# Kernel tuning notes

Measured on AMD Instinct MI355X. Metric: run time of the kernel, lower is better.

Reference implementation:

```python
import jax, jax.numpy as jnp
from jax import lax

D_MODEL = 1024
BATCH = 8
SEQ = 2048
DEPTH = 2

GRID_W = 64
CTX_LEN = 256
Q_BLOCK = 128
ROPE_THETA = 10000.0
EPS = 1e-6

GQA_HEADS = 8
GQA_KV_HEADS = 2
GQA_GROUP = GQA_HEADS // GQA_KV_HEADS
GQA_HEAD_DIM = 64
GQA_SCALE = GQA_HEAD_DIM ** -0.5
MLA_HEADS = 8
MLA_Q_RANK = 384
MLA_KV_RANK = 256
MLA_NOPE_DIM = 64
MLA_ROPE_DIM = 32
MLA_V_DIM = 64
MLA_SCALE = (MLA_NOPE_DIM + MLA_ROPE_DIM) ** -0.5
MLA_UQ_WIDTH = MLA_HEADS * (MLA_NOPE_DIM + MLA_ROPE_DIM)
MLA_UKV_WIDTH = MLA_HEADS * (MLA_NOPE_DIM + MLA_V_DIM)
FOURIER_GROUPS = 4
FOURIER_GROUP_DIM = 128
FOURIER_WIDTH = FOURIER_GROUPS * FOURIER_GROUP_DIM
N_BRANCH = 3
FFN_HIDDEN = -(-8 * D_MODEL // (3 * 256)) * 256

IN_WIDTHS = (
    GQA_HEADS * GQA_HEAD_DIM,
    GQA_KV_HEADS * GQA_HEAD_DIM,
    GQA_KV_HEADS * GQA_HEAD_DIM,
    MLA_Q_RANK,
    MLA_KV_RANK,
    MLA_ROPE_DIM,
    FOURIER_WIDTH,
    N_BRANCH * D_MODEL,
)
IN_WIDTH = sum(IN_WIDTHS)


def rms_norm(x, g):
    xf = x.astype(jnp.float32)
    y = xf * lax.rsqrt(jnp.mean(xf * xf, axis=-1, keepdims=True) + EPS)
    return (y * g.astype(jnp.float32)).astype(x.dtype)


def modulate(x, g, shift, scale):
    return rms_norm(x, g) * (1 + scale) + shift


def split_in(p):
    idx, acc = [], 0
    for w in IN_WIDTHS[:-1]:
        acc += w
        idx.append(acc)
    return jnp.split(p, idx, axis=-1)


def axial_rope_tables(rows, dim):
    row_id = jnp.repeat(jnp.arange(rows), GRID_W)
    col_id = jnp.tile(jnp.arange(GRID_W), rows)
    half = dim // 2
    freqs = ROPE_THETA ** (-jnp.arange(0, half, 2, dtype=jnp.float32) / half)

    def axis_angles(pos):
        ang = pos.astype(jnp.float32)[:, None] * freqs[None, :]
        return jnp.concatenate([ang, ang], axis=-1)

    ang = jnp.concatenate([axis_angles(row_id), axis_angles(col_id)], axis=-1)
    return jnp.cos(ang), jnp.sin(ang)


def apply_rope(x, cos, sin):
    dim = x.shape[-1]
    q = dim // 4
    xr = x.reshape(*x.shape[:-1], 2, 2, q)
    rot = jnp.concatenate([-xr[..., 1:2, :], xr[..., 0:1, :]], axis=-2).reshape(x.shape)
    out = x.astype(jnp.float32) * cos[None, :, None, :] + rot.astype(jnp.float32) * sin[None, :, None, :]
    return out.astype(x.dtype)


def attend(q, k, v, scale):
    B, N = q.shape[:2]
    nb = N // Q_BLOCK
    qb = jnp.moveaxis(q.reshape(B, nb, Q_BLOCK, *q.shape[2:]), 1, 0)

    def one_block(qblk):
        s = jnp.einsum('bqkgd,bmkd->bkgqm', qblk, k, preferred_element_type=jnp.float32) * scale
        p = jax.nn.softmax(s, axis=-1).astype(v.dtype)
        return jnp.einsum('bkgqm,bmke->bqkge', p, v)

    o = lax.map(one_block, qb)
    o = jnp.moveaxis(o, 0, 1)
    return o.reshape(B, N, -1)


def gqa_queries(pq, g_q, rope):
    B, N, _ = pq.shape
    q = rms_norm(pq.reshape(B, N, GQA_HEADS, GQA_HEAD_DIM), g_q)
    if rope is not None:
        q = apply_rope(q, *rope)
    return q.reshape(B, N, GQA_KV_HEADS, GQA_GROUP, GQA_HEAD_DIM)


def gqa_keys_values(pk, pv, g_k, rope):
    B, N, _ = pk.shape
    k = rms_norm(pk.reshape(B, N, GQA_KV_HEADS, GQA_HEAD_DIM), g_k)
    if rope is not None:
        k = apply_rope(k, *rope)
    v = pv.reshape(B, N, GQA_KV_HEADS, GQA_HEAD_DIM)
    return k, v


def mla_queries(pcq, g_cq, w_uq, g_qn, g_qr, rope):
    B, N, _ = pcq.shape
    q = (rms_norm(pcq, g_cq) @ w_uq).reshape(B, N, MLA_HEADS, MLA_NOPE_DIM + MLA_ROPE_DIM)
    qn = rms_norm(q[..., :MLA_NOPE_DIM], g_qn)
    qr = rms_norm(q[..., MLA_NOPE_DIM:], g_qr)
    if rope is not None:
        qr = apply_rope(qr, *rope)
    return jnp.concatenate([qn, qr], axis=-1)[:, :, :, None, :]


def mla_keys_values(pckv, pkr, g_ckv, w_ukv, g_kn, g_kr, rope):
    B, N, _ = pckv.shape
    kv = (rms_norm(pckv, g_ckv) @ w_ukv).reshape(B, N, MLA_HEADS, MLA_NOPE_DIM + MLA_V_DIM)
    kn = rms_norm(kv[..., :MLA_NOPE_DIM], g_kn)
    v = kv[..., MLA_NOPE_DIM:]
    kr = rms_norm(pkr, g_kr)[:, :, None, :]
    if rope is not None:
        kr = apply_rope(kr, *rope)
    k = jnp.concatenate([kn, jnp.broadcast_to(kr, (B, N, MLA_HEADS, MLA_ROPE_DIM))], axis=-1)
    return k, v


def fourier_mix(pf):
    B, N, _ = pf.shape
    f = pf.astype(jnp.float32).reshape(B, N, FOURIER_GROUPS, FOURIER_GROUP_DIM)
    f = jnp.fft.fft2(f, axes=(1, 3), norm="ortho").real
    return f.reshape(B, N, FOURIER_WIDTH).astype(pf.dtype)


def merge_branches(ya, yb, yc, pg, b_gate, w_br_a, w_br_b, w_br_c, w_out):
    B, N, _ = pg.shape
    g = jax.nn.sigmoid((pg + b_gate).astype(jnp.float32)).astype(ya.dtype)
    g = g.reshape(B, N, N_BRANCH, D_MODEL)
    m = g[:, :, 0] * (ya @ w_br_a) + g[:, :, 1] * (yb @ w_br_b) + g[:, :, 2] * (yc @ w_br_c)
    return m @ w_out


def swiglu(h, w_in, w_out):
    gate, up = jnp.split(h @ w_in, 2, axis=-1)
    return (jax.nn.silu(gate) * up) @ w_out


def setup_inputs(seed: int = 0) -> dict:
    key = jax.random.key(seed)
    ks = jax.random.split(key, 32)
    L, D = DEPTH, D_MODEL
    f32 = jnp.float32

    def w(k, shape, fan_in, gain=1.0):
        return jax.random.normal(k, shape, f32) * (gain * fan_in ** -0.5)

    def gain(k, shape):
        return 1.0 + 0.1 * jax.random.normal(k, shape, f32)

    def bias(k, shape):
        return 0.01 * jax.random.normal(k, shape, f32)

    return {
        "x": jax.random.normal(ks[0], (BATCH, SEQ, D), f32),
        "c": jax.random.normal(ks[1], (BATCH, D), f32),
        "ctx": jax.random.normal(ks[2], (BATCH, CTX_LEN, D), f32),
        "c_ctx": jax.random.normal(ks[3], (D,), f32),
        "w_mod": w(ks[4], (L, D, 6 * D), D, 0.5),
        "b_mod": bias(ks[5], (L, 6 * D)),
        "g_norm1": gain(ks[6], (L, D)),
        "g_norm2": gain(ks[7], (L, D)),
        "w_in": w(ks[8], (L, D, IN_WIDTH), D),
        "g_q_gqa": gain(ks[9], (L, GQA_HEAD_DIM)),
        "g_k_gqa": gain(ks[10], (L, GQA_HEAD_DIM)),
        "g_cq": gain(ks[11], (L, MLA_Q_RANK)),
        "g_ckv": gain(ks[12], (L, MLA_KV_RANK)),
        "w_uq": w(ks[13], (L, MLA_Q_RANK, MLA_UQ_WIDTH), MLA_Q_RANK),
        "w_ukv": w(ks[14], (L, MLA_KV_RANK, MLA_UKV_WIDTH), MLA_KV_RANK),
        "g_q_nope": gain(ks[15], (L, MLA_NOPE_DIM)),
        "g_k_nope": gain(ks[16], (L, MLA_NOPE_DIM)),
        "g_q_rope": gain(ks[17], (L, MLA_ROPE_DIM)),
        "g_k_rope": gain(ks[18], (L, MLA_ROPE_DIM)),
        "b_gate": bias(ks[19], (L, N_BRANCH * D)),
        "w_br_a": w(ks[20], (L, GQA_HEADS * GQA_HEAD_DIM, D), GQA_HEADS * GQA_HEAD_DIM),
        "w_br_b": w(ks[21], (L, MLA_HEADS * MLA_V_DIM, D), MLA_HEADS * MLA_V_DIM),
        "w_br_c": w(ks[22], (L, FOURIER_WIDTH, D), FOURIER_WIDTH),
        "w_out": w(ks[23], (L, D, D), D),
        "w_ffn_in": w(ks[24], (L, D, 2 * FFN_HIDDEN), D),
        "w_ffn_out": w(ks[25], (L, FFN_HIDDEN, D), FFN_HIDDEN),
    }


def reference(x, c, ctx, c_ctx, w_mod, b_mod, g_norm1, g_norm2, w_in, g_q_gqa, g_k_gqa,
              g_cq, g_ckv, w_uq, w_ukv, g_q_nope, g_k_nope, g_q_rope, g_k_rope, b_gate,
              w_br_a, w_br_b, w_br_c, w_out, w_ffn_in, w_ffn_out):
    B, N, D = x.shape
    ROWS = N // GRID_W
    rope_a = axial_rope_tables(ROWS, GQA_HEAD_DIM)
    rope_b = axial_rope_tables(ROWS, MLA_ROPE_DIM)
    silu_c = jax.nn.silu(c)
    silu_cc = jax.nn.silu(c_ctx)
    xc = ctx

    for l in range(DEPTH):
        last = l == DEPTH - 1
        mod = (silu_c @ w_mod[l] + b_mod[l])[:, None, :]
        mod_c = (silu_cc @ w_mod[l] + b_mod[l])[None, None, :]
        sh1, sc1, gt1, sh2, sc2, gt2 = jnp.split(mod, 6, axis=-1)
        csh1, csc1, cgt1, csh2, csc2, cgt2 = jnp.split(mod_c, 6, axis=-1)

        h = modulate(x, g_norm1[l], sh1, sc1)
        hc = modulate(xc, g_norm1[l], csh1, csc1)
        p_q, p_k, p_v, p_cq, p_ckv, p_kr, p_f, p_g = split_in(h @ w_in[l])
        c_q, c_k, c_v, c_cq, c_ckv, c_kr, c_f, c_g = split_in(hc @ w_in[l])

        kc_a, vc_a = gqa_keys_values(c_k, c_v, g_k_gqa[l], None)
        kc_b, vc_b = mla_keys_values(c_ckv, c_kr, g_ckv[l], w_ukv[l], g_k_nope[l], g_k_rope[l], None)

        q_a = gqa_queries(p_q, g_q_gqa[l], rope_a)
        k_a, v_a = gqa_keys_values(p_k, p_v, g_k_gqa[l], rope_a)
        ya = attend(q_a, jnp.concatenate([kc_a, k_a], axis=1),
                    jnp.concatenate([vc_a, v_a], axis=1), GQA_SCALE)
        q_b = mla_queries(p_cq, g_cq[l], w_uq[l], g_q_nope[l], g_q_rope[l], rope_b)
        k_b, v_b = mla_keys_values(p_ckv, p_kr, g_ckv[l], w_ukv[l], g_k_nope[l], g_k_rope[l], rope_b)
        yb = attend(q_b, jnp.concatenate([kc_b, k_b], axis=1),
                    jnp.concatenate([vc_b, v_b], axis=1), MLA_SCALE)
        yc = fourier_mix(p_f)

        x_new = x + gt1 * merge_branches(ya, yb, yc, p_g, b_gate[l], w_br_a[l], w_br_b[l],
                                         w_br_c[l], w_out[l])
        x_new = x_new + gt2 * swiglu(modulate(x_new, g_norm2[l], sh2, sc2), w_ffn_in[l], w_ffn_out[l])

        if not last:
            qc_a = gqa_queries(c_q, g_q_gqa[l], None)
            yca = attend(qc_a, kc_a, vc_a, GQA_SCALE)
            qc_b = mla_queries(c_cq, g_cq[l], w_uq[l], g_q_nope[l], g_q_rope[l], None)
            ycb = attend(qc_b, kc_b, vc_b, MLA_SCALE)
            ycc = fourier_mix(c_f)
            xc = xc + cgt1 * merge_branches(yca, ycb, ycc, c_g, b_gate[l], w_br_a[l], w_br_b[l],
                                            w_br_c[l], w_out[l])
            xc = xc + cgt2 * swiglu(modulate(xc, g_norm2[l], csh2, csc2), w_ffn_in[l], w_ffn_out[l])

        x = x_new

    return x
```

## Files before the change

kernel.hip:

```cpp
#include <hip/hip_runtime.h>
#include <hip/hip_cooperative_groups.h>
#include <cstdint>
#include <cstdio>
namespace cg = cooperative_groups;

#ifndef MK_MULTI
#define MK_MULTI 0
#endif

#define LAS __attribute__((address_space(3)))
typedef unsigned short bf16;
typedef short bf16x8 __attribute__((ext_vector_type(8)));
typedef short s16x4 __attribute__((ext_vector_type(4)));
typedef float f32x2 __attribute__((ext_vector_type(2)));
typedef float f32x4 __attribute__((ext_vector_type(4)));
typedef float f32x16 __attribute__((ext_vector_type(16)));
typedef unsigned u32x2 __attribute__((ext_vector_type(2)));
typedef unsigned u32x4 __attribute__((ext_vector_type(4)));
typedef __bf16 bf16x2_t __attribute__((ext_vector_type(2)));

constexpr int DM = 1024, NB = 8, SEQ = 2048, CTX = 256, NKEY = CTX + SEQ;
constexpr int ML = NB * SEQ, MC = NB * CTX, MT = ML + MC;
constexpr int INW = 5024, NINP = 5120;
constexpr int FFH = 2816;
// ... 609 lines not shown
        float sacc = 0.f;
#pragma unroll
        for (int r = 0; r < 16; ++r) { p0[r] = __builtin_amdgcn_exp2f(p0[r] - mrun); p1[r] = __builtin_amdgcn_exp2f(p1[r] - mrun); sacc += p0[r] + p1[r]; }
        l_reg += sacc;
        u32x4 w0, w1, w2, w3;
        w0 = (u32x4){cvtpk(p0[0], p0[1]), cvtpk(p0[2], p0[3]), cvtpk(p0[4], p0[5]), cvtpk(p0[6], p0[7])};
        w1 = (u32x4){cvtpk(p0[8], p0[9]), cvtpk(p0[10], p0[11]), cvtpk(p0[12], p0[13]), cvtpk(p0[14], p0[15])};
        w2 = (u32x4){cvtpk(p1[0], p1[1]), cvtpk(p1[2], p1[3]), cvtpk(p1[4], p1[5]), cvtpk(p1[6], p1[7])};
        w3 = (u32x4){cvtpk(p1[8], p1[9]), cvtpk(p1[10], p1[11]), cvtpk(p1[12], p1[13]), cvtpk(p1[14], p1[15])};
        pv(o, vb0 + buf * VSLOT, __builtin_bit_cast(bf16x8, w0), __builtin_bit_cast(bf16x8, w1), __builtin_bit_cast(bf16x8, w2), __builtin_bit_cast(bf16x8, w3));
    }
#undef DMA_TILE
    { auto rr = __builtin_amdgcn_permlane32_swap(__float_as_uint(l_reg), __float_as_uint(l_reg), false, false); l_reg = __uint_as_float(rr[0]) + __uint_as_float(rr[1]); }
    if (hi == 0) wsf[32 + r32] = l_reg;
    asm volatile("s_waitcnt lgkmcnt(0)" ::: "memory");
    float rli[16];
#pragma unroll
    for (int r = 0; r < 16; ++r) rli[r] = __builtin_amdgcn_rcpf(wsf[32 + crow(r, hi)]);
    LAS bf16* stg = (LAS bf16*)(shm + L_OST) + wid * 2048;
#pragma unroll
    for (int r = 0; r < 16; ++r) { const int orow = crow(r, hi);
#pragma unroll
        for (int d0 = 0; d0 < 2; ++d0) stg[orow * 64 + d0 * 32 + r32] = (bf16)(cvtpk(o[d0][r] * rli[r], 0.f) & 0xffffu); }
    asm volatile("s_waitcnt lgkmcnt(0)" ::: "memory");
    bf16* Ow = O + (size_t)(wid * 32) * po;
#pragma unroll
    for (int i = 0; i < 4; ++i) { const int row = i * 8 + (lane >> 3), ch = lane & 7; const u32x4 v = *(const LAS u32x4*)(stg + row * 64 + ch * 8); *(u32x4*)(Ow + (size_t)row * po + ch * 8) = v; }
    asm volatile("s_waitcnt lgkmcnt(0)" ::: "memory");
    __syncthreads();
}
}


namespace att64 {
using att::crow;
constexpr int NSLOT = 3, SLOTB = 8192;
constexpr int LDS_K = 0, LDS_V = NSLOT * SLOTB, LDS_WS = 2 * NSLOT * SLOTB, LDS_OST = LDS_WS + NWAVES * 64 * 4, LDS_BYTES_ = LDS_OST + NWAVES * 4096;
#define SBAR() __builtin_amdgcn_sched_barrier(0)
__device__ __forceinline__ void glds16(const void* gsrc, unsigned lds_dst) { unsigned keep;
    asm volatile("s_mov_b32 %0, m0\n\ts_mov_b32 m0, %2\n\ts_nop 0\n\tglobal_load_lds_dwordx4 %1, off\n\ts_mov_b32 m0, %0" : "=&s"(keep) : "v"(gsrc), "s"(lds_dst) : "memory"); }
__device__ __forceinline__ float max3f(float a, float b, float c) { float r; asm("v_max3_f32 %0, %1, %2, %3" : "=v"(r) : "v"(a), "v"(b), "v"(c)); return r; }
__device__ __forceinline__ float max2f(float a, float b) { float r; asm("v_max_f32_e32 %0, %1, %2" : "=v"(r) : "v"(a), "v"(b)); return r; }
__device__ __forceinline__ float fadd_s(float a, float b) { float r; asm("v_add_f32_e32 %0, %1, %2" : "=v"(r) : "v"(a), "v"(b)); return r; }
__device__ __forceinline__ float fsub_s(float a, float b) { float r; asm("v_sub_f32_e32 %0, %1, %2" : "=v"(r) : "v"(a), "v"(b)); return r; }
#define WAIT_BAR(N) asm volatile("s_waitcnt vmcnt(" #N ") lgkmcnt(0)\n\ts_barrier" ::: "memory")
__device__ __forceinline__ void qkt(f32x16& p0, f32x16& p1, const char* Kslot, const bf16x8* qr, const f32x16& negm, int r32, int hi) {
    const char* kb = Kslot + hi * 1024 + r32 * 16;
#pragma unroll
    for (int d0 = 0; d0 < 4; ++d0) {
        const bf16x8 b0 = *reinterpret_cast<const bf16x8*>(kb + d0 * 2048);
        const bf16x8 b1 = *reinterpret_cast<const bf16x8*>(kb + d0 * 2048 + 512);
        if (d0 == 0) { p0 = __builtin_amdgcn_mfma_f32_32x32x16_bf16(b0, qr[0], negm, 0, 0, 0); p1 = __builtin_amdgcn_mfma_f32_32x32x16_bf16(b1, qr[0], negm, 0, 0, 0); }
        else { p0 = __builtin_amdgcn_mfma_f32_32x32x16_bf16(b0, qr[d0], p0, 0, 0, 0); p1 = __builtin_amdgcn_mfma_f32_32x32x16_bf16(b1, qr[d0], p1, 0, 0, 0); } }
}
typedef __attribute__((address_space(3))) const char* lds_cptr;
typedef short v4i16_t __attribute__((ext_vector_type(4)));
__device__ __forceinline__ void kload8(bf16x8* kf, lds_cptr kp) {
    kf[0] = *(const LAS bf16x8*)(kp);        kf[1] = *(const LAS bf16x8*)(kp + 512);
    kf[2] = *(const LAS bf16x8*)(kp + 2048); kf[3] = *(const LAS bf16x8*)(kp + 2560);
    kf[4] = *(const LAS bf16x8*)(kp + 4096); kf[5] = *(const LAS bf16x8*)(kp + 4608);
    kf[6] = *(const LAS bf16x8*)(kp + 6144); kf[7] = *(const LAS bf16x8*)(kp + 6656);
}
__device__ __forceinline__ void kload2(bf16x8* kf, lds_cptr kp, int j) { kf[2 * j] = *(const LAS bf16x8*)(kp + j * 2048); kf[2 * j + 1] = *(const LAS bf16x8*)(kp + j * 2048 + 512); }
__device__ __forceinline__ s16x4 vtr(lds_cptr p) { return __builtin_bit_cast(s16x4, __builtin_amdgcn_ds_read_tr16_b64_v4i16((LAS v4i16_t*)p)); }
__device__ __forceinline__ float rowmax(const f32x16& p0, const f32x16& p1) {
    float a = max3f(p0[0], p0[1], p1[0]), b = max3f(p0[2], p0[3], p1[1]); a = max3f(a, p1[2], p1[3]);
#pragma unroll
    for (int r = 4; r < 16; r += 4) { a = max3f(a, p0[r], p0[r + 1]); b = max3f(b, p0[r + 2], p0[r + 3]); a = max3f(a, p1[r], p1[r + 1]); b = max3f(b, p1[r + 2], p1[r + 3]); }
    const float m = max2f(a, b);
    auto rr = __builtin_amdgcn_permlane32_swap(__float_as_uint(m), __float_as_uint(m), false, false);
    return max2f(__uint_as_float(rr[0]), __uint_as_float(rr[1]));
}
template <int THRL>
__device__ __forceinline__ void attn_unit(const bf16* Q, int pq, const bf16* __restrict__ Kh, const bf16* __restrict__ Vh, int pkv, bf16* O, int po, int NT, char* shm) {
    int tid = threadIdx.x; asm volatile("" : "+v"(tid));
    const int lane = tid & 63, r32 = lane & 31, hi = lane >> 5; const int wid = __builtin_amdgcn_readfirstlane(tid >> 6);
    const bf16* Qw = Q + (size_t)(wid * 32) * pq;
    const unsigned lds0 = (unsigned)(uintptr_t)shm;
    float* wsf = (float*)(shm + LDS_WS) + wid * 64;
    const bf16* ksrc = Kh + (size_t)lane * pkv + wid * 8;
    const bf16* vsrc = Vh + (size_t)(16 * (wid & 3) + (lane >> 2)) * pkv + (wid >> 2) * 32 + (lane & 3) * 8;
    const unsigned kdst = lds0 + LDS_K + wid * 1024, vdst = lds0 + LDS_V + wid * 1024;
#define DMA_K(t, slot) glds16(ksrc + (size_t)(t) * 64 * pkv, (unsigned)__builtin_amdgcn_readfirstlane(kdst + (slot)))
#define DMA_V(t, slot) glds16(vsrc + (size_t)(t) * 64 * pkv, (unsigned)__builtin_amdgcn_readfirstlane(vdst + (slot)))
    const int vb0 = (int)(lds0 + LDS_V) + ((lane >> 4) & 1) * 32 + (lane & 3) * 8 + (4 * hi + ((lane & 15) >> 2)) * 64;
    const char* Kbase = shm + LDS_K; bf16x8 kf[8];
    const lds_cptr shm3 = (lds_cptr)shm; const lds_cptr kp0 = shm3 + LDS_K + hi * 1024 + r32 * 16; const lds_cptr vp0 = shm3 + LDS_V + ((lane >> 4) & 1) * 32 + (lane & 3) * 8 + (4 * hi + ((lane & 15) >> 2)) * 64;
    DMA_K(0, 0); DMA_V(0, 0); DMA_K(1, SLOTB);
    bf16x8 qr[4];
#pragma unroll
    for (int d0 = 0; d0 < 4; ++d0) qr[d0] = *reinterpret_cast<const bf16x8*>(&Qw[(size_t)r32 * pq + d0 * 16 + hi * 8]);
    float mhat = 0.f, l_reg = 0.f; f32x16 o[2]; o[0] = f32x16{}; o[1] = f32x16{}; f32x16 negm = f32x16{}; asm volatile("" : "+v"(negm));
    bool resc = false;
#define START(P0, P1) do { const float rm = rowmax(P0, P1); resc = false; \
    { const float dl = rm; mhat = fadd_s(mhat, dl); \
      _Pragma("unroll") for (int r = 0; r < 16; ++r) { P0[r] = fsub_s(P0[r], dl); P1[r] = fsub_s(P1[r], dl); } \
      _Pragma("unroll") for (int r = 0; r < 16; ++r) negm[r] = -mhat; asm volatile("" : "+v"(negm)); } \
    _Pragma("unroll") for (int r = 0; r < 16; ++r) P0[r] = __builtin_amdgcn_exp2f(P0[r]); } while (0)
#define RESC() do { if (resc) { asm volatile("s_waitcnt lgkmcnt(0)" ::: "memory"); \
      _Pragma("unroll") for (int d_ = 0; d_ < 2; ++d_) _Pragma("unroll") for (int r = 0; r < 16; ++r) o[d_][r] *= wsf[crow(r, hi)]; } } while (0)
    f32x16 pA0, pA1, pB0, pB1;
    int sl_prev = 0, sl_cur = 0, sl_next = SLOTB;
#define ROT() do { sl_prev = sl_cur; sl_cur = sl_next; sl_next = (sl_next == (NSLOT - 1) * SLOTB) ? 0 : sl_next + SLOTB; } while (0)
    DMA_K(2, 2 * SLOTB);
    WAIT_BAR(3);
    qkt(pA0, pA1, Kbase, qr, negm, r32, hi); asm volatile("s_nop 15\n\ts_nop 7" : "+v"(pA0), "+v"(pA1));
    START(pA0, pA1);
    _Pragma("unroll") for (int r = 0; r < 16; ++r) pA1[r] = __builtin_amdgcn_exp2f(pA1[r]);
    WAIT_BAR(0);
    DMA_K(3, 0); DMA_V(1, SLOTB);
    ROT();
    kload8(kf, kp0 + sl_cur);
    WAIT_BAR(2);
    s16x4 vlo[8], vhi[8]; u32x4 pw0, pw1, pw2, pw3;
#define PKW(P, B) cvtpk(P[B], P[B + 1])
#define PAF(k) __builtin_bit_cast(bf16x8, pw##k)
#define VFR(i) (bf16x8){vlo[i][0], vlo[i][1], vlo[i][2], vlo[i][3], vhi[i][0], vhi[i][1], vhi[i][2], vhi[i][3]}
#define PIN(x) asm volatile("" : "+v"(x))
#define MX3(a, b, c) __builtin_fmaxf(__builtin_fmaxf((a), (b)), (c))
#define GAPA(MF, A0, A1, A2, A3, W0, W1, PW) do { MF; sacc += A0; sacc += A1; sacc += A2; sacc += A3; PIN(sacc); W0; W1; PIN(PW); SBAR(); } while (0)
#define EX(v) __builtin_amdgcn_exp2f(v)
#define GAPB(MF, X, B) do { MF; X[B] = EX(X[B]); X[B + 1] = EX(X[B + 1]); X[B + 2] = EX(X[B + 2]); X[B + 3] = EX(X[B + 3]); PIN(X); SBAR(); } while (0)
#define VRD(i) do { vlo[i] = vtr(vp_ + (((i) >> 2) * 4096 + ((i) & 3) * 1024)); vhi[i] = vtr(vp_ + (((i) >> 2) * 4096 + ((i) & 3) * 1024 + 512)); } while (0)
#define KRD(G, j) do { if (G) { kload2(kf, kp0 + sl_next, j); SBAR(); } } while (0)
#define STEP(C0, C1, P0, P1, t, GK, GV, GL) do { SBAR(); \
    const lds_cptr vp_ = vp0 + sl_prev; \
    VRD(0); SBAR(); float sacc = (P0[0] + P0[1]); \
    GAPA(C0 = __builtin_amdgcn_mfma_f32_32x32x16_bf16(kf[0], qr[0], negm, 0, 0, 0), P0[2], P0[3], P0[4], P0[5],     pw0[0] = PKW(P0, 0), pw0[1] = PKW(P0, 2), pw0); \
    VRD(4); SBAR(); GAPA(C1 = __builtin_amdgcn_mfma_f32_32x32x16_bf16(kf[1], qr[0], negm, 0, 0, 0), P0[6], P0[7], P0[8], P0[9],     pw0[2] = PKW(P0, 4), pw0[3] = PKW(P0, 6), pw0); \
    VRD(1); SBAR(); GAPA(C0 = __builtin_amdgcn_mfma_f32_32x32x16_bf16(kf[2], qr[1], C0, 0, 0, 0),   P0[10], P0[11], P0[12], P0[13], pw1[0] = PKW(P0, 8), pw1[1] = PKW(P0, 10), pw1); \
    VRD(5); SBAR(); GAPA(C1 = __builtin_amdgcn_mfma_f32_32x32x16_bf16(kf[3], qr[1], C1, 0, 0, 0),   P0[14], P0[15], P1[0], P1[1],   pw1[2] = PKW(P0, 12), pw1[3] = PKW(P0, 14), pw1); \
    VRD(2); SBAR(); GAPA(C0 = __builtin_amdgcn_mfma_f32_32x32x16_bf16(kf[4], qr[2], C0, 0, 0, 0),   P1[2], P1[3], P1[4], P1[5],     pw2[0] = PKW(P1, 0), pw2[1] = PKW(P1, 2), pw2); \
    VRD(6); SBAR(); GAPA(C1 = __builtin_amdgcn_mfma_f32_32x32x16_bf16(kf[5], qr[2], C1, 0, 0, 0),   P1[6], P1[7], P1[8], P1[9],     pw2[2] = PKW(P1, 4), pw2[3] = PKW(P1, 6), pw2); \
    VRD(3); SBAR(); GAPA(C0 = __builtin_amdgcn_mfma_f32_32x32x16_bf16(kf[6], qr[3], C0, 0, 0, 0),   P1[10], P1[11], P1[12], P1[13], pw3[0] = PKW(P1, 8), pw3[1] = PKW(P1, 10), pw3); \
    VRD(7); SBAR(); GAPA(C1 = __builtin_amdgcn_mfma_f32_32x32x16_bf16(kf[7], qr[3], C1, 0, 0, 0),   P1[14], P1[15], 0.f, 0.f,       pw3[2] = PKW(P1, 12), pw3[3] = PKW(P1, 14), pw3); \
    l_reg += sacc; \
    if (GK) { DMA_K((t) + 3, sl_cur); } if (GV) { DMA_V((t) + 1, sl_next); } \
    { float a = MX3(C0[0], C0[1], C1[0]), b = MX3(C0[2], C0[3], C1[1]); a = MX3(a, C1[2], C1[3]); \
      _Pragma("unroll") for (int r = 4; r < 16; r += 4) { a = MX3(a, C0[r], C0[r + 1]); b = MX3(b, C0[r + 2], C0[r + 3]); a = MX3(a, C1[r], C1[r + 1]); b = MX3(b, C1[r + 2], C1[r + 3]); } \
      float rm = __builtin_fmaxf(a, b); { auto rr = __builtin_amdgcn_permlane32_swap(__float_as_uint(rm), __float_as_uint(rm), false, false); rm = __builtin_fmaxf(__uint_as_float(rr[0]), __uint_as_float(rr[1])); } \
      resc = false; \
      if (__builtin_expect(__any(rm > (float)THRL), 0)) { const float dl = __builtin_fmaxf(rm, 0.f); mhat += dl; \
        _Pragma("unroll") for (int r = 0; r < 16; ++r) { C0[r] -= dl; C1[r] -= dl; } \
        _Pragma("unroll") for (int r = 0; r < 16; ++r) negm[r] = -mhat; asm volatile("" : "+v"(negm)); \
        const float f = __builtin_amdgcn_exp2f(-dl); l_reg *= f; if (hi == 0) wsf[r32] = f; resc = true; } } \
    SBAR(); \
    GAPB(o[0] = __builtin_amdgcn_mfma_f32_32x32x16_bf16(PAF(0), VFR(0), o[0], 0, 0, 0), C0, 0); \
    GAPB(o[1] = __builtin_amdgcn_mfma_f32_32x32x16_bf16(PAF(0), VFR(4), o[1], 0, 0, 0), C0, 4); \
    KRD(GL, 0); GAPB(o[0] = __builtin_amdgcn_mfma_f32_32x32x16_bf16(PAF(1), VFR(1), o[0], 0, 0, 0), C0, 8); \
    KRD(GL, 1); GAPB(o[1] = __builtin_amdgcn_mfma_f32_32x32x16_bf16(PAF(1), VFR(5), o[1], 0, 0, 0), C0, 12); \
    KRD(GL, 2); GAPB(o[0] = __builtin_amdgcn_mfma_f32_32x32x16_bf16(PAF(2), VFR(2), o[0], 0, 0, 0), C1, 0); \
    KRD(GL, 3); GAPB(o[1] = __builtin_amdgcn_mfma_f32_32x32x16_bf16(PAF(2), VFR(6), o[1], 0, 0, 0), C1, 4); \
    GAPB(o[0] = __builtin_amdgcn_mfma_f32_32x32x16_bf16(PAF(3), VFR(3), o[0], 0, 0, 0), C1, 8); \
    GAPB(o[1] = __builtin_amdgcn_mfma_f32_32x32x16_bf16(PAF(3), VFR(7), o[1], 0, 0, 0), C1, 12); \
    } while (0)
    int t = 1;
    for (; t + 5 < NT; t += 2) {
        STEP(pB0, pB1, pA0, pA1, t, true, true, true);     WAIT_BAR(2); RESC(); ROT();
        STEP(pA0, pA1, pB0, pB1, t + 1, true, true, true); WAIT_BAR(2); RESC(); ROT();
    }
#define ENDW(tt) do { if ((tt) + 3 < NT) { WAIT_BAR(2); } else if ((tt) + 2 < NT) { WAIT_BAR(1); } else { WAIT_BAR(0); } } while (0)
    for (; t + 1 < NT; t += 2) {
        STEP(pB0, pB1, pA0, pA1, t, (t + 3 < NT), (t + 1 < NT), (t + 1 < NT));     ENDW(t);     RESC(); ROT();
        STEP(pA0, pA1, pB0, pB1, t + 1, (t + 4 < NT), (t + 2 < NT), (t + 2 < NT)); ENDW(t + 1); RESC(); ROT();
    }
    STEP(pB0, pB1, pA0, pA1, NT - 1, false, false, false); RESC();
    { float sacc = pB0[0] + pB0[1]; _Pragma("unroll") for (int r = 2; r < 16; ++r) sacc += pB0[r]; _Pragma("unroll") for (int r = 0; r < 16; ++r) sacc += pB1[r]; l_reg += sacc;
      pw0 = (u32x4){PKW(pB0, 0), PKW(pB0, 2), PKW(pB0, 4), PKW(pB0, 6)}; pw1 = (u32x4){PKW(pB0, 8), PKW(pB0, 10), PKW(pB0, 12), PKW(pB0, 14)}; pw2 = (u32x4){PKW(pB1, 0), PKW(pB1, 2), PKW(pB1, 4), PKW(pB1, 6)}; pw3 = (u32x4){PKW(pB1, 8), PKW(pB1, 10), PKW(pB1, 12), PKW(pB1, 14)};
      SBAR(); att::pv(o, vb0 + sl_cur, PAF(0), PAF(1), PAF(2), PAF(3)); }
#undef PKW
#undef PAF
#undef VFR
#undef PIN
#undef MX3
#undef GAPA
#undef GAPB
#undef EX
#undef VRD
#undef KRD
#undef STEP
#undef ENDW
    { auto rr = __builtin_amdgcn_permlane32_swap(__float_as_uint(l_reg), __float_as_uint(l_reg), false, false); l_reg = __uint_as_float(rr[0]) + __uint_as_float(rr[1]); }
    if (hi == 0) wsf[32 + r32] = l_reg; asm volatile("s_waitcnt lgkmcnt(0)" ::: "memory");
    float rli[16];
#pragma unroll
    for (int r = 0; r < 16; ++r) rli[r] = __builtin_amdgcn_rcpf(wsf[32 + crow(r, hi)]);
    bf16* Ow = O + (size_t)(wid * 32) * po;
    { bf16* stg = (bf16*)(shm + LDS_OST) + wid * 2048;
#pragma unroll
      for (int r = 0; r < 16; ++r) { const int orow = crow(r, hi);
#pragma unroll
        for (int d0 = 0; d0 < 2; ++d0) stg[orow * 64 + d0 * 32 + r32] = (bf16)(cvtpk(o[d0][r] * rli[r], 0.f) & 0xffffu); }
      asm volatile("s_waitcnt lgkmcnt(0)" ::: "memory");
#pragma unroll
// ... 277 lines not shown
            bf16* ZT = L1 ? (bf16*)(ws + O_ZT1) : (bf16*)outp; bf16* ZTC = (bf16*)outp + (size_t)8 * 512 * 4096;
            switch (sub) {
            case 0: if (SUB_ON(0)) {
                if (L1) convert_weights_main(F, kp, 1);
                for (int rep_ = 0; rep_ < REP(2); ++rep_) norm_pass(F, xin_lat, xin_ctx, HB, kin(kp, 6) + l * 1024, mod_l, 0, MT);
            } break;
            case 1: if (SUB_ON(1)) {
                EpiIn E{QA, KA, VA, CQ, CKV, KB, PF, GT, stat_cq, stat_ckv, kin(kp, 9) + l * 64, kin(kp, 10) + l * 64, kin(kp, 18) + l * 32, kin(kp, 19) + l * 3072, ropeA, ropeB};
                const Gemm g{1024, 1024, 1024};
                RectSched S{L1 ? 64 : 72, 8, 0, G, c, 1, ~0ull, (const char*)HB, 0, 0, (const char*)(ws + O_WIN), (size_t)256 * 1024 * 2, (size_t)256 * 1024 * 2, 0};
                pg8::gemm_phase(F.lds, g, S, E);
                if (L1) { RectSched S2{8, 3, 64, G, c, 1, 0x542ull, (const char*)HB, 0, 0, (const char*)(ws + O_WIN), (size_t)256 * 1024 * 2, (size_t)256 * 1024 * 2, 0};
                    pg8::gemm_phase(F.lds, g, S2, E); }
            } break;
            case 2: if (SUB_ON(2)) {
                for (int rep_ = 0; rep_ < REP(4); ++rep_) { EpiUq E{QBN, QBR, stat_cq, kin(kp, 15) + l * 64, kin(kp, 17) + l * 32, ropeB}; const Gemm g{384, 384, 384};
                  RectSched S{L1 ? 64 : 72, 3, 0, G, c, 1, ~0ull, (const char*)CQ, 0, 0, (const char*)(ws + O_WUQ), (size_t)256 * 384 * 2, (size_t)256 * 384 * 2, 0};
                  pg8::gemm_phase(F.lds, g, S, E); }
                for (int rep_ = 0; rep_ < REP(8); ++rep_) { EpiUkv E{KB, VB, stat_ckv, kin(kp, 16) + l * 64}; const Gemm g{256, 256, 256};
                  RectSched S{72, 4, 0, G, c, 1, ~0ull, (const char*)CKV, 0, 0, (const char*)(ws + O_WUKV), (size_t)256 * 256 * 2, (size_t)256 * 256 * 2, 0};
                  pg8::gemm_phase(F.lds, g, S, E); }
                for (int rep_ = 0; rep_ < REP(16); ++rep_) { EpiF1 E{ZT, 2048}; const Gemm g{128, 512, 128};
                  F1Sched S{8, G, c, 0, 2048, 256, (const char*)(ws + O_DFTC), (const char*)PF};
                  pg8::gemm_phase(F.lds, g, S, E); }
                if (!L1) { EpiF1 E{ZTC, 256}; const Gemm g{128, 512, 128};
                  F1Sched S{1, G, c, ML, 256, 32, (const char*)(ws + O_DFTC), (const char*)PF};
                  pg8::gemm_phase(F.lds, g, S, E); }
            } break;
            case 3: if (SUB_ON(3)) {
                LAS unsigned char* shm = F.lds;
                if (TIME_REP & 32) for (int i = 0;; ++i) {
                    const int L = i * G + c; if (L >= 512) break; const int qb = L & 7, h = (L >> 3) & 7, b = L >> 6;
                    const size_t row0 = (size_t)b * SEQ + qb * 256; const size_t key0 = (size_t)b * NKEY;
                    att64::attn_unit<8>(QA + row0 * 512 + h * 64, 512, KA + key0 * 128 + (h >> 2) * 64, VA + key0 * 128 + (h >> 2) * 64, 128, CQ + row0 * 512 + h * 64, 512, NKEY / 64, (char*)lds_raw);
                }
                if (TIME_REP & 64) for (int i = 0;; ++i) {
                    const int L = i * G + c; if (L >= 512) break; const int qb = L & 7, h = (L >> 3) & 7, b = L >> 6;
                    const size_t row0 = (size_t)b * SEQ + qb * 256; const size_t key0 = (size_t)b * NKEY;
                    att::attn_unit<96>(QBN + row0 * 512 + h * 64, 512, QBR + row0 * 256 + h * 32, 256, KB + key0 * 768 + h * 96, 768, VB + key0 * 512 + h * 64, 512, CQ + row0 * 512 + h * 64, 512, NKEY / 64, shm);
                }
                for (int i = 0;; ++i) {
                    const int L = i * G + c; if (L >= 512) break; const int qb = L & 7, h = (L >> 3) & 7, b = L >> 6;
                    const size_t row0 = (size_t)b * SEQ + qb * 256; const size_t key0 = (size_t)b * NKEY;
                    att64::attn_unit<8>(QA + row0 * 512 + h * 64, 512, KA + key0 * 128 + (h >> 2) * 64, VA + key0 * 128 + (h >> 2) * 64, 128, QA + row0 * 512 + h * 64, 512, NKEY / 64, (char*)lds_raw);
                }
                for (int i = 0;; ++i) {
                    const int L = i * G + c; if (L >= 512) break; const int qb = L & 7, h = (L >> 3) & 7, b = L >> 6;
                    const size_t row0 = (size_t)b * SEQ + qb * 256; const size_t key0 = (size_t)b * NKEY;
                    att::attn_unit<96>(QBN + row0 * 512 + h * 64, 512, QBR + row0 * 256 + h * 32, 256, KB + key0 * 768 + h * 96, 768, VB + key0 * 512 + h * 64, 512, QBN + row0 * 512 + h * 64, 512, NKEY / 64, shm);
                }
                if (!L1) {
                    for (int i = 0;; ++i) {
                        const int L = i * G + c; if (L >= 128) break; const int h = L & 7, b = (L >> 3) & 7; const bool mla = L >= 64;
                        const size_t row0 = (size_t)ML + b * CTX; const size_t key0 = (size_t)b * NKEY;
                        if (!mla) att64::attn_unit<8>(QA + row0 * 512 + h * 64, 512, KA + key0 * 128 + (h >> 2) * 64, VA + key0 * 128 + (h >> 2) * 64, 128, QA + row0 * 512 + h * 64, 512, CTX / 64, (char*)lds_raw);
                        else att::attn_unit<96>(QBN + row0 * 512 + h * 64, 512, QBR + row0 * 256 + h * 32, 256, KB + key0 * 768 + h * 96, 768, VB + key0 * 512 + h * 64, 512, QBN + row0 * 512 + h * 64, 512, CTX / 64, shm);
                    }
                }
                for (int rep_ = 0; rep_ < REP(128); ++rep_) { EpiStore E{YC, 512}; const Gemm g{4096, 4096, 4096};
                  F2Sched S{8, G, (c + 128) % G, 0, 2048, 128, (const char*)(ws + O_DN), (const char*)ZT, 4096};
                  pg8::gemm_phase(F.lds, g, S, E); }
                if (!L1) { EpiStore E{YC, 512}; const Gemm g{512, 512, 512};
                  F2Sched S{1, G, c, ML, 256, 16, (const char*)(ws + O_DN256), (const char*)ZTC, 512};
                  pg8::gemm_phase(F.lds, g, S, E); }
            } break;
            case 4: if (SUB_ON(4)) {
                EpiIn E{QA, KA, VA, CQ, CKV, KB, PF, GT, stat_cq, stat_ckv, kin(kp, 9) + l * 64, kin(kp, 10) + l * 64, kin(kp, 18) + l * 32, kin(kp, 19) + l * 3072, ropeA, ropeB};
                const Gemm g{1024, 1024, 1024};
                RectSched S{nMt, 12, 0, G, c, 1, ~0ull, (const char*)HB, 0, 0, (const char*)(ws + O_WIN) + (size_t)8 * 256 * 1024 * 2, (size_t)256 * 1024 * 2, (size_t)256 * 1024 * 2, 0};
                struct PnShift { RectSched s; __device__ __forceinline__ bool next(int i, Unit& u) const { if (!s.next(i, u)) return false; u.pn += 8; return true; } } S8{S};
                for (int rep_ = 0; rep_ < REP(256); ++rep_) pg8::gemm_phase(F.lds, g, S8, E);
            } break;
            case 5: if (SUB_ON(5)) {
                for (int rep_ = 0; rep_ < REP(512); ++rep_) { EpiMerge E{GT, MB}; const Gemm g{512, 1536, 512};
                RectSched S{nMt, 4, 0, G, c, 3, ~0ull, (const char*)QA, (size_t)((const char*)QBN - (const char*)QA), (size_t)((const char*)YC - (const char*)QA), (const char*)(ws + O_WBR), (size_t)256 * 512 * 2, (size_t)256 * 1536 * 2, (size_t)512 * 2};
                pg8::gemm_phase(F.lds, g, S, E); }
            } break;
            case 6: if (SUB_ON(6)) {
                EpiRes E{xin_lat, xin_ctx, outp, XC, mod_l + 2048}; const Gemm g{1024, 1024, 1024};
                RectSched S{nMt, 4, 0, G, c, 1, ~0ull, (const char*)MB, 0, 0, (const char*)(ws + O_WOUT), (size_t)256 * 1024 * 2, (size_t)256 * 1024 * 2, 0};
                pg8::gemm_phase(F.lds, g, S, E);
            } break;
            case 7: if (SUB_ON(7)) {
                for (int rep_ = 0; rep_ < REP(1024); ++rep_) convert_weights_ffn(F, kp, l);
                for (int rep_ = 0; rep_ < REP(2048); ++rep_) norm_pass(F, outp, XC, HB, kin(kp, 7) + l * 1024, mod_l, 3072, L1 ? ML : MT);
            } break;
            case 8: if (SUB_ON(8)) {
                for (int rep_ = 0; rep_ < REP(4096); ++rep_) { EpiSwiglu E{ACT}; const Gemm g{1024, 1024, 1024};
                RectSched S{nMt, 22, 0, G, c, 1, ~0ull, (const char*)HB, 0, 0, (const char*)(ws + O_WFI), (size_t)256 * 1024 * 2, (size_t)256 * 1024 * 2, 0};
// ... 41 lines not shown
```

Baseline: 2.833 ms.

## Generalize pipelined 64-dim attention kernel to MLA 96-dim keys and rebalance scheduling

The DMA-pipelined attention unit, which used a triple-buffered K slot and interleaved MFMA/softmax, is templated on head depth so it also handles MLA's 96-dim keys (64 nope plus 32 rope). It does this with a larger K slot, a second K DMA per tile and two extra MFMA pairs. MLA attention now uses this path instead of the older att::attn_unit. The GQA work distribution for 256 blocks is reassigned so blocks with c<128 take three units and the rest take one. The context attention loop is also offset so it lands on the less-loaded blocks. This costs more LDS and VGPR pressure, and register spills are possible at the larger depth.

Result: faster. 2.739 ms (-3.3%).

```diff
diff --git a/kernel.hip b/kernel.hip
--- a/kernel.hip
+++ b/kernel.hip
@@ -665,10 +665,9 @@
 }
 
 
-namespace att64 {
+namespace attq {
 using att::crow;
-constexpr int NSLOT = 3, SLOTB = 8192;
-constexpr int LDS_K = 0, LDS_V = NSLOT * SLOTB, LDS_WS = 2 * NSLOT * SLOTB, LDS_OST = LDS_WS + NWAVES * 64 * 4, LDS_BYTES_ = LDS_OST + NWAVES * 4096;
+constexpr int NSLOT = 3;
 #define SBAR() __builtin_amdgcn_sched_barrier(0)
 __device__ __forceinline__ void glds16(const void* gsrc, unsigned lds_dst) { unsigned keep;
     asm volatile("s_mov_b32 %0, m0\n\ts_mov_b32 m0, %2\n\ts_nop 0\n\tglobal_load_lds_dwordx4 %1, off\n\ts_mov_b32 m0, %0" : "=&s"(keep) : "v"(gsrc), "s"(lds_dst) : "memory"); }
@@ -676,11 +675,12 @@
 __device__ __forceinline__ float max2f(float a, float b) { float r; asm("v_max_f32_e32 %0, %1, %2" : "=v"(r) : "v"(a), "v"(b)); return r; }
 __device__ __forceinline__ float fadd_s(float a, float b) { float r; asm("v_add_f32_e32 %0, %1, %2" : "=v"(r) : "v"(a), "v"(b)); return r; }
 __device__ __forceinline__ float fsub_s(float a, float b) { float r; asm("v_sub_f32_e32 %0, %1, %2" : "=v"(r) : "v"(a), "v"(b)); return r; }
-#define WAIT_BAR(N) asm volatile("s_waitcnt vmcnt(" #N ") lgkmcnt(0)\n\ts_barrier" ::: "memory")
-__device__ __forceinline__ void qkt(f32x16& p0, f32x16& p1, const char* Kslot, const bf16x8* qr, const f32x16& negm, int r32, int hi) {
+template <int N> __device__ __forceinline__ void wait_bar() { asm volatile("s_waitcnt vmcnt(%0) lgkmcnt(0)\n\ts_barrier" :: "n"(N) : "memory"); }
+#define WAIT_BAR(N) wait_bar<(N)>()
+template <int ND> __device__ __forceinline__ void qkt(f32x16& p0, f32x16& p1, const char* Kslot, const bf16x8* qr, const f32x16& negm, int r32, int hi) {
     const char* kb = Kslot + hi * 1024 + r32 * 16;
 #pragma unroll
-    for (int d0 = 0; d0 < 4; ++d0) {
+    for (int d0 = 0; d0 < ND; ++d0) {
         const bf16x8 b0 = *reinterpret_cast<const bf16x8*>(kb + d0 * 2048);
         const bf16x8 b1 = *reinterpret_cast<const bf16x8*>(kb + d0 * 2048 + 512);
         if (d0 == 0) { p0 = __builtin_amdgcn_mfma_f32_32x32x16_bf16(b0, qr[0], negm, 0, 0, 0); p1 = __builtin_amdgcn_mfma_f32_32x32x16_bf16(b1, qr[0], negm, 0, 0, 0); }
@@ -688,11 +688,12 @@
 }
 typedef __attribute__((address_space(3))) const char* lds_cptr;
 typedef short v4i16_t __attribute__((ext_vector_type(4)));
-__device__ __forceinline__ void kload8(bf16x8* kf, lds_cptr kp) {
+template <int ND> __device__ __forceinline__ void kloadall(bf16x8* kf, lds_cptr kp) {
     kf[0] = *(const LAS bf16x8*)(kp);        kf[1] = *(const LAS bf16x8*)(kp + 512);
     kf[2] = *(const LAS bf16x8*)(kp + 2048); kf[3] = *(const LAS bf16x8*)(kp + 2560);
     kf[4] = *(const LAS bf16x8*)(kp + 4096); kf[5] = *(const LAS bf16x8*)(kp + 4608);
     kf[6] = *(const LAS bf16x8*)(kp + 6144); kf[7] = *(const LAS bf16x8*)(kp + 6656);
+    if constexpr (ND == 6) { kf[8] = *(const LAS bf16x8*)(kp + 8192); kf[9] = *(const LAS bf16x8*)(kp + 8704); kf[10] = *(const LAS bf16x8*)(kp + 10240); kf[11] = *(const LAS bf16x8*)(kp + 10752); }
 }
 __device__ __forceinline__ void kload2(bf16x8* kf, lds_cptr kp, int j) { kf[2 * j] = *(const LAS bf16x8*)(kp + j * 2048); kf[2 * j + 1] = *(const LAS bf16x8*)(kp + j * 2048 + 512); }
 __device__ __forceinline__ s16x4 vtr(lds_cptr p) { return __builtin_bit_cast(s16x4, __builtin_amdgcn_ds_read_tr16_b64_v4i16((LAS v4i16_t*)p)); }
@@ -704,25 +705,32 @@
     auto rr = __builtin_amdgcn_permlane32_swap(__float_as_uint(m), __float_as_uint(m), false, false);
     return max2f(__uint_as_float(rr[0]), __uint_as_float(rr[1]));
 }
-template <int THRL>
-__device__ __forceinline__ void attn_unit(const bf16* Q, int pq, const bf16* __restrict__ Kh, const bf16* __restrict__ Vh, int pkv, bf16* O, int po, int NT, char* shm) {
+template <int ND, int THRL>
+__device__ __forceinline__ void attn_unit(const bf16* Q, int pq, const bf16* Qr, int pqr, const bf16* __restrict__ Kh, int pk, const bf16* __restrict__ Vh, int pkv, bf16* O, int po, int NT, char* shm) {
+    constexpr int SLOTB = (ND == 6) ? 12288 : 8192, KD = (ND == 6) ? 2 : 1;
+    constexpr int LDS_K = 0, LDS_V = NSLOT * SLOTB, LDS_WS = 2 * NSLOT * SLOTB, LDS_OST = LDS_WS + NWAVES * 64 * 4;
     int tid = threadIdx.x; asm volatile("" : "+v"(tid));
     const int lane = tid & 63, r32 = lane & 31, hi = lane >> 5; const int wid = __builtin_amdgcn_readfirstlane(tid >> 6);
     const bf16* Qw = Q + (size_t)(wid * 32) * pq;
     const unsigned lds0 = (unsigned)(uintptr_t)shm;
     float* wsf = (float*)(shm + LDS_WS) + wid * 64;
-    const bf16* ksrc = Kh + (size_t)lane * pkv + wid * 8;
+    const bf16* ksrc = Kh + (size_t)lane * pk + wid * 8;
+    const bf16* ksrc2 = Kh + (size_t)lane * pk + (8 + (wid & 3)) * 8;
+    const unsigned kdst2 = lds0 + LDS_K + (8 + (wid & 3)) * 1024; (void)ksrc2; (void)kdst2;
     const bf16* vsrc = Vh + (size_t)(16 * (wid & 3) + (lane >> 2)) * pkv + (wid >> 2) * 32 + (lane & 3) * 8;
     const unsigned kdst = lds0 + LDS_K + wid * 1024, vdst = lds0 + LDS_V + wid * 1024;
-#define DMA_K(t, slot) glds16(ksrc + (size_t)(t) * 64 * pkv, (unsigned)__builtin_amdgcn_readfirstlane(kdst + (slot)))
+#define DMA_K(t, slot) do { glds16(ksrc + (size_t)(t) * 64 * pk, (unsigned)__builtin_amdgcn_readfirstlane(kdst + (slot))); if constexpr (ND == 6) glds16(ksrc2 + (size_t)(t) * 64 * pk, (unsigned)__builtin_amdgcn_readfirstlane(kdst2 + (slot))); } while (0)
 #define DMA_V(t, slot) glds16(vsrc + (size_t)(t) * 64 * pkv, (unsigned)__builtin_amdgcn_readfirstlane(vdst + (slot)))
     const int vb0 = (int)(lds0 + LDS_V) + ((lane >> 4) & 1) * 32 + (lane & 3) * 8 + (4 * hi + ((lane & 15) >> 2)) * 64;
-    const char* Kbase = shm + LDS_K; bf16x8 kf[8];
+    const char* Kbase = shm + LDS_K; bf16x8 kf[2 * ND];
     const lds_cptr shm3 = (lds_cptr)shm; const lds_cptr kp0 = shm3 + LDS_K + hi * 1024 + r32 * 16; const lds_cptr vp0 = shm3 + LDS_V + ((lane >> 4) & 1) * 32 + (lane & 3) * 8 + (4 * hi + ((lane & 15) >> 2)) * 64;
     DMA_K(0, 0); DMA_V(0, 0); DMA_K(1, SLOTB);
-    bf16x8 qr[4];
+    bf16x8 qr[ND];
 #pragma unroll
     for (int d0 = 0; d0 < 4; ++d0) qr[d0] = *reinterpret_cast<const bf16x8*>(&Qw[(size_t)r32 * pq + d0 * 16 + hi * 8]);
+    if constexpr (ND == 6) {
+#pragma unroll
+        for (int d0 = 4; d0 < 6; ++d0) qr[d0] = *reinterpret_cast<const bf16x8*>(&Qr[(size_t)(wid * 32 + r32) * pqr + (d0 - 4) * 16 + hi * 8]); }
     float mhat = 0.f, l_reg = 0.f; f32x16 o[2]; o[0] = f32x16{}; o[1] = f32x16{}; f32x16 negm = f32x16{}; asm volatile("" : "+v"(negm));
     bool resc = false;
 #define START(P0, P1) do { const float rm = rowmax(P0, P1); resc = false; \
@@ -736,15 +744,15 @@
     int sl_prev = 0, sl_cur = 0, sl_next = SLOTB;
 #define ROT() do { sl_prev = sl_cur; sl_cur = sl_next; sl_next = (sl_next == (NSLOT - 1) * SLOTB) ? 0 : sl_next + SLOTB; } while (0)
     DMA_K(2, 2 * SLOTB);
-    WAIT_BAR(3);
-    qkt(pA0, pA1, Kbase, qr, negm, r32, hi); asm volatile("s_nop 15\n\ts_nop 7" : "+v"(pA0), "+v"(pA1));
+    WAIT_BAR(1 + 2 * KD);
+    qkt<ND>(pA0, pA1, Kbase, qr, negm, r32, hi); asm volatile("s_nop 15\n\ts_nop 7" : "+v"(pA0), "+v"(pA1));
     START(pA0, pA1);
     _Pragma("unroll") for (int r = 0; r < 16; ++r) pA1[r] = __builtin_amdgcn_exp2f(pA1[r]);
     WAIT_BAR(0);
     DMA_K(3, 0); DMA_V(1, SLOTB);
     ROT();
-    kload8(kf, kp0 + sl_cur);
-    WAIT_BAR(2);
+    kloadall<ND>(kf, kp0 + sl_cur);
+    WAIT_BAR(KD + 1);
     s16x4 vlo[8], vhi[8]; u32x4 pw0, pw1, pw2, pw3;
 #define PKW(P, B) cvtpk(P[B], P[B + 1])
 #define PAF(k) __builtin_bit_cast(bf16x8, pw##k)
@@ -767,6 +775,8 @@
     VRD(6); SBAR(); GAPA(C1 = __builtin_amdgcn_mfma_f32_32x32x16_bf16(kf[5], qr[2], C1, 0, 0, 0),   P1[6], P1[7], P1[8], P1[9],     pw2[2] = PKW(P1, 4), pw2[3] = PKW(P1, 6), pw2); \
     VRD(3); SBAR(); GAPA(C0 = __builtin_amdgcn_mfma_f32_32x32x16_bf16(kf[6], qr[3], C0, 0, 0, 0),   P1[10], P1[11], P1[12], P1[13], pw3[0] = PKW(P1, 8), pw3[1] = PKW(P1, 10), pw3); \
     VRD(7); SBAR(); GAPA(C1 = __builtin_amdgcn_mfma_f32_32x32x16_bf16(kf[7], qr[3], C1, 0, 0, 0),   P1[14], P1[15], 0.f, 0.f,       pw3[2] = PKW(P1, 12), pw3[3] = PKW(P1, 14), pw3); \
+    if constexpr (ND == 6) { C0 = __builtin_amdgcn_mfma_f32_32x32x16_bf16(kf[8], qr[4], C0, 0, 0, 0); SBAR(); C1 = __builtin_amdgcn_mfma_f32_32x32x16_bf16(kf[9], qr[4], C1, 0, 0, 0); SBAR(); \
+      C0 = __builtin_amdgcn_mfma_f32_32x32x16_bf16(kf[10], qr[5], C0, 0, 0, 0); SBAR(); C1 = __builtin_amdgcn_mfma_f32_32x32x16_bf16(kf[11], qr[5], C1, 0, 0, 0); SBAR(); } \
     l_reg += sacc; \
     if (GK) { DMA_K((t) + 3, sl_cur); } if (GV) { DMA_V((t) + 1, sl_next); } \
     { float a = MX3(C0[0], C0[1], C1[0]), b = MX3(C0[2], C0[3], C1[1]); a = MX3(a, C1[2], C1[3]); \
@@ -784,15 +794,15 @@
     KRD(GL, 1); GAPB(o[1] = __builtin_amdgcn_mfma_f32_32x32x16_bf16(PAF(1), VFR(5), o[1], 0, 0, 0), C0, 12); \
     KRD(GL, 2); GAPB(o[0] = __builtin_amdgcn_mfma_f32_32x32x16_bf16(PAF(2), VFR(2), o[0], 0, 0, 0), C1, 0); \
     KRD(GL, 3); GAPB(o[1] = __builtin_amdgcn_mfma_f32_32x32x16_bf16(PAF(2), VFR(6), o[1], 0, 0, 0), C1, 4); \
-    GAPB(o[0] = __builtin_amdgcn_mfma_f32_32x32x16_bf16(PAF(3), VFR(3), o[0], 0, 0, 0), C1, 8); \
-    GAPB(o[1] = __builtin_amdgcn_mfma_f32_32x32x16_bf16(PAF(3), VFR(7), o[1], 0, 0, 0), C1, 12); \
+    if constexpr (ND == 6) { KRD(GL, 4); } GAPB(o[0] = __builtin_amdgcn_mfma_f32_32x32x16_bf16(PAF(3), VFR(3), o[0], 0, 0, 0), C1, 8); \
+    if constexpr (ND == 6) { KRD(GL, 5); } GAPB(o[1] = __builtin_amdgcn_mfma_f32_32x32x16_bf16(PAF(3), VFR(7), o[1], 0, 0, 0), C1, 12); \
     } while (0)
     int t = 1;
     for (; t + 5 < NT; t += 2) {
-        STEP(pB0, pB1, pA0, pA1, t, true, true, true);     WAIT_BAR(2); RESC(); ROT();
-        STEP(pA0, pA1, pB0, pB1, t + 1, true, true, true); WAIT_BAR(2); RESC(); ROT();
-    }
-#define ENDW(tt) do { if ((tt) + 3 < NT) { WAIT_BAR(2); } else if ((tt) + 2 < NT) { WAIT_BAR(1); } else { WAIT_BAR(0); } } while (0)
+        STEP(pB0, pB1, pA0, pA1, t, true, true, true);     WAIT_BAR(KD + 1); RESC(); ROT();
+        STEP(pA0, pA1, pB0, pB1, t + 1, true, true, true); WAIT_BAR(KD + 1); RESC(); ROT();
+    }
+#define ENDW(tt) do { if ((tt) + 3 < NT) { WAIT_BAR(KD + 1); } else if ((tt) + 2 < NT) { WAIT_BAR(1); } else { WAIT_BAR(0); } } while (0)
     for (; t + 1 < NT; t += 2) {
         STEP(pB0, pB1, pA0, pA1, t, (t + 3 < NT), (t + 1 < NT), (t + 1 < NT));     ENDW(t);     RESC(); ROT();
         STEP(pA0, pA1, pB0, pB1, t + 1, (t + 4 < NT), (t + 2 < NT), (t + 2 < NT)); ENDW(t + 1); RESC(); ROT();
@@ -1136,29 +1146,30 @@
                 if (TIME_REP & 32) for (int i = 0;; ++i) {
                     const int L = i * G + c; if (L >= 512) break; const int qb = L & 7, h = (L >> 3) & 7, b = L >> 6;
                     const size_t row0 = (size_t)b * SEQ + qb * 256; const size_t key0 = (size_t)b * NKEY;
-                    att64::attn_unit<8>(QA + row0 * 512 + h * 64, 512, KA + key0 * 128 + (h >> 2) * 64, VA + key0 * 128 + (h >> 2) * 64, 128, CQ + row0 * 512 + h * 64, 512, NKEY / 64, (char*)lds_raw);
+                    attq::attn_unit<4, 8>(QA + row0 * 512 + h * 64, 512, nullptr, 0, KA + key0 * 128 + (h >> 2) * 64, 128, VA + key0 * 128 + (h >> 2) * 64, 128, CQ + row0 * 512 + h * 64, 512, NKEY / 64, (char*)lds_raw);
                 }
                 if (TIME_REP & 64) for (int i = 0;; ++i) {
                     const int L = i * G + c; if (L >= 512) break; const int qb = L & 7, h = (L >> 3) & 7, b = L >> 6;
                     const size_t row0 = (size_t)b * SEQ + qb * 256; const size_t key0 = (size_t)b * NKEY;
-                    att::attn_unit<96>(QBN + row0 * 512 + h * 64, 512, QBR + row0 * 256 + h * 32, 256, KB + key0 * 768 + h * 96, 768, VB + key0 * 512 + h * 64, 512, CQ + row0 * 512 + h * 64, 512, NKEY / 64, shm);
+                    attq::attn_unit<6, 8>(QBN + row0 * 512 + h * 64, 512, QBR + row0 * 256 + h * 32, 256, KB + key0 * 768 + h * 96, 768, VB + key0 * 512 + h * 64, 512, CQ + row0 * 512 + h * 64, 512, NKEY / 64, (char*)lds_raw);
+                }
+                for (int i = 0;; ++i) {
+                    int L; if (G == 256) { if (c < 128) { if (i >= 3) break; L = c + 128 * i; } else { if (i >= 1) break; L = 384 + (c - 128); } } else { L = i * G + c; if (L >= 512) break; }
+                    const int qb = L & 7, h = (L >> 3) & 7, b = L >> 6;
+                    const size_t row0 = (size_t)b * SEQ + qb * 256; const size_t key0 = (size_t)b * NKEY;
+                    attq::attn_unit<4, 8>(QA + row0 * 512 + h * 64, 512, nullptr, 0, KA + key0 * 128 + (h >> 2) * 64, 128, VA + key0 * 128 + (h >> 2) * 64, 128, QA + row0 * 512 + h * 64, 512, NKEY / 64, (char*)lds_raw);
                 }
                 for (int i = 0;; ++i) {
                     const int L = i * G + c; if (L >= 512) break; const int qb = L & 7, h = (L >> 3) & 7, b = L >> 6;
                     const size_t row0 = (size_t)b * SEQ + qb * 256; const size_t key0 = (size_t)b * NKEY;
-                    att64::attn_unit<8>(QA + row0 * 512 + h * 64, 512, KA + key0 * 128 + (h >> 2) * 64, VA + key0 * 128 + (h >> 2) * 64, 128, QA + row0 * 512 + h * 64, 512, NKEY / 64, (char*)lds_raw);
-                }
-                for (int i = 0;; ++i) {
-                    const int L = i * G + c; if (L >= 512) break; const int qb = L & 7, h = (L >> 3) & 7, b = L >> 6;
-                    const size_t row0 = (size_t)b * SEQ + qb * 256; const size_t key0 = (size_t)b * NKEY;
-                    att::attn_unit<96>(QBN + row0 * 512 + h * 64, 512, QBR + row0 * 256 + h * 32, 256, KB + key0 * 768 + h * 96, 768, VB + key0 * 512 + h * 64, 512, QBN + row0 * 512 + h * 64, 512, NKEY / 64, shm);
+                    attq::attn_unit<6, 8>(QBN + row0 * 512 + h * 64, 512, QBR + row0 * 256 + h * 32, 256, KB + key0 * 768 + h * 96, 768, VB + key0 * 512 + h * 64, 512, QBN + row0 * 512 + h * 64, 512, NKEY / 64, (char*)lds_raw);
                 }
                 if (!L1) {
                     for (int i = 0;; ++i) {
-                        const int L = i * G + c; if (L >= 128) break; const int h = L & 7, b = (L >> 3) & 7; const bool mla = L >= 64;
+                        const int L = i * G + ((c + 128) % G); if (L >= 128) break; const int h = L & 7, b = (L >> 3) & 7; const bool mla = L >= 64;
                         const size_t row0 = (size_t)ML + b * CTX; const size_t key0 = (size_t)b * NKEY;
-                        if (!mla) att64::attn_unit<8>(QA + row0 * 512 + h * 64, 512, KA + key0 * 128 + (h >> 2) * 64, VA + key0 * 128 + (h >> 2) * 64, 128, QA + row0 * 512 + h * 64, 512, CTX / 64, (char*)lds_raw);
-                        else att::attn_unit<96>(QBN + row0 * 512 + h * 64, 512, QBR + row0 * 256 + h * 32, 256, KB + key0 * 768 + h * 96, 768, VB + key0 * 512 + h * 64, 512, QBN + row0 * 512 + h * 64, 512, CTX / 64, shm);
+                        if (!mla) attq::attn_unit<4, 8>(QA + row0 * 512 + h * 64, 512, nullptr, 0, KA + key0 * 128 + (h >> 2) * 64, 128, VA + key0 * 128 + (h >> 2) * 64, 128, QA + row0 * 512 + h * 64, 512, CTX / 64, (char*)lds_raw);
+                        else attq::attn_unit<6, 8>(QBN + row0 * 512 + h * 64, 512, QBR + row0 * 256 + h * 32, 256, KB + key0 * 768 + h * 96, 768, VB + key0 * 512 + h * 64, 512, QBN + row0 * 512 + h * 64, 512, CTX / 64, (char*)lds_raw);
                     }
                 }
                 for (int rep_ = 0; rep_ < REP(128); ++rep_) { EpiStore E{YC, 512}; const Gemm g{4096, 4096, 4096};
```
